# Kernel optimization log

Hardware: AMD Instinct MI355X
Metric: run time of the kernel (lower is better)

## Reference

```python
import jax
import jax.numpy as jnp
from jax import lax
import numpy as np

D_MODEL = 1024
BATCH = 8
SEQ = 8192
DEPTH = 2

GLA_HEADS = 4
GLA_DK = 64
GLA_DV = 128
GLA_GATE_RANK = 16
GLA_GATE_TEMP = 16.0
GLA_CHUNK = 64
NSA_HEADS = 8
NSA_KV_GROUPS = 2
NSA_HPG = NSA_HEADS // NSA_KV_GROUPS
NSA_DH = 64
NSA_CMP_BLOCK = 32
NSA_CMP_STRIDE = 16
NSA_CMP_HIDDEN = 128
NSA_SEL_BLOCK = 64
NSA_TOPN = 16
NSA_WINDOW = 512
NSA_QBLOCK = 128
NSA_BRANCHES = 3
SGU_WIDTH = 2 * D_MODEL
SGU_GROUPS = 8
SGU_CHUNK = 128
FFN_HIDDEN = 4 * D_MODEL
NORM_EPS = 1e-6
NEG_BIG = -1e30
POS_BIG = 1e30

EVEN_PROJ_SIZES = (GLA_HEADS * GLA_DK, GLA_HEADS * GLA_DK, GLA_HEADS * GLA_DV, GLA_GATE_RANK, GLA_HEADS * GLA_DV, NSA_HEADS * NSA_DH, NSA_KV_GROUPS * NSA_DH, NSA_KV_GROUPS * NSA_DH, NSA_KV_GROUPS * NSA_DH, NSA_KV_GROUPS * NSA_DH, NSA_KV_GROUPS * NSA_DH, NSA_KV_GROUPS * NSA_DH, NSA_HEADS * NSA_BRANCHES)
EVEN_PROJ_WIDTH = sum(EVEN_PROJ_SIZES)
EVEN_MIX_WIDTH = GLA_HEADS * GLA_DV + NSA_HEADS * NSA_DH


def _rms_norm(x, g):
    xf = x.astype(jnp.float32)
    y = xf * lax.rsqrt(jnp.mean(xf * xf, axis=-1, keepdims=True) + NORM_EPS)
    return (y * g).astype(x.dtype)


def _masked_softmax(s, mask):
    m = mask.astype(jnp.float32)
    s = jnp.where(mask, s, NEG_BIG)
    p = jnp.exp(s - jnp.max(s, axis=-1, keepdims=True)) * m
    return p / jnp.maximum(jnp.sum(p, axis=-1, keepdims=True), 1e-30)


def _squared_relu_mlp(x, w1, w2):
    h = jax.nn.relu(x @ w1)
    return (h * h) @ w2


def _gla(q, k, v, g_lr, r, w_gate, b_gate, norm_g):
    f32 = jnp.float32
    bsz, seq, _ = q.shape
    c = GLA_CHUNK
    nc = seq // c
    glog = jax.nn.log_sigmoid((g_lr @ w_gate + b_gate).astype(f32)) / GLA_GATE_TEMP

    def chunks(t, d):
        return t.astype(f32).reshape(bsz, nc, c, GLA_HEADS, d).transpose(0, 3, 1, 2, 4)

    qc = chunks(q, GLA_DK) * (GLA_DK ** -0.5)
    kc = chunks(k, GLA_DK)
    vc = chunks(v, GLA_DV)
    b = jnp.cumsum(chunks(glog, GLA_DK), axis=3)
    b_last = b[:, :, :, -1:, :]
    q_t = qc * jnp.exp(b)
    k_t = kc * jnp.exp(-b)
    k_end = kc * jnp.exp(b_last - b)
    causal = jnp.tril(jnp.ones((c, c), dtype=bool))
    a = jnp.where(causal, jnp.einsum('bhnid,bhnjd->bhnij', q_t, k_t), 0.0)
    o_intra = jnp.einsum('bhnij,bhnjv->bhniv', a, vc)
    ds = jnp.einsum('bhnjd,bhnjv->bhndv', k_end, vc)
    decay = jnp.exp(b_last[:, :, :, 0, :])

    def step(state, inp):
        dec, d = inp
        return dec[..., None] * state + d, state

    s0 = jnp.zeros((bsz, GLA_HEADS, GLA_DK, GLA_DV), f32)
    _, s_prev = lax.scan(step, s0, (jnp.moveaxis(decay, 2, 0), jnp.moveaxis(ds, 2, 0)))
    s_prev = jnp.moveaxis(s_prev, 0, 2)
    o = o_intra + jnp.einsum('bhnid,bhndv->bhniv', q_t, s_prev)
    o = o.transpose(0, 2, 3, 1, 4).reshape(bsz, seq, GLA_HEADS, GLA_DV)
    o = o * lax.rsqrt(jnp.mean(o * o, axis=-1, keepdims=True) + NORM_EPS) * norm_g
    o = o.reshape(bsz, seq, GLA_HEADS * GLA_DV) * jax.nn.silu(r.astype(f32))
    return o.astype(q.dtype)


def _nsa(q, kc, vc, ks, vs, kw, vw, gate_logits, cmp_pos, cmp_w1, cmp_w2):
    f32 = jnp.float32
    bsz, seq, _ = q.shape
    g_n, hpg, dh, qb_len, w = NSA_KV_GROUPS, NSA_HPG, NSA_DH, NSA_QBLOCK, NSA_WINDOW
    n_qb = seq // qb_len
    n_cmp = (seq - NSA_CMP_BLOCK) // NSA_CMP_STRIDE + 1
    n_sel = seq // NSA_SEL_BLOCK
    topn = min(NSA_TOPN, n_sel)
    scale = dh ** -0.5

    def kv_heads(t):
        return t.reshape(bsz, seq, g_n, dh)

    cmp_idx = jnp.arange(n_cmp)[:, None] * NSA_CMP_STRIDE + jnp.arange(NSA_CMP_BLOCK)[None, :]

    def compress(t, i):
        blocks = kv_heads(t)[:, cmp_idx] + cmp_pos[i][None, None, :, None, :]
        blocks = blocks.transpose(0, 3, 1, 2, 4).reshape(bsz, g_n, n_cmp, NSA_CMP_BLOCK * dh)
        return jax.nn.gelu(blocks @ cmp_w1[i]) @ cmp_w2[i]

    k_cmp = compress(kc, 0)
    v_cmp = compress(vc, 1)
    cmp_start = jnp.arange(n_cmp) * NSA_CMP_STRIDE
    cmp_end = cmp_start + NSA_CMP_BLOCK - 1
    sel_start = jnp.arange(n_sel) * NSA_SEL_BLOCK
    overlap = ((cmp_start[:, None] < sel_start[None, :] + NSA_SEL_BLOCK)
               & (cmp_start[:, None] + NSA_CMP_BLOCK > sel_start[None, :])).astype(f32)

    k_sel = kv_heads(ks).reshape(bsz, n_sel, NSA_SEL_BLOCK, g_n, dh).transpose(0, 3, 1, 2, 4)
    v_sel = kv_heads(vs).reshape(bsz, n_sel, NSA_SEL_BLOCK, g_n, dh).transpose(0, 3, 1, 2, 4)
    pad = ((0, 0), (0, 0), (w, 0), (0, 0))
    k_win = jnp.pad(kv_heads(kw).transpose(0, 2, 1, 3), pad)
    v_win = jnp.pad(kv_heads(vw).transpose(0, 2, 1, 3), pad)

    qb = (q * scale).reshape(bsz, n_qb, qb_len, g_n, hpg, dh).transpose(1, 0, 3, 4, 2, 5)
    gb = jax.nn.sigmoid(gate_logits.astype(f32)).reshape(bsz, n_qb, qb_len, g_n, hpg, NSA_BRANCHES)
    gb = gb.transpose(1, 0, 3, 4, 2, 5)
    b_ix = jnp.arange(bsz)[:, None, None, None]
    g_ix = jnp.arange(g_n)[None, :, None, None]
    within = jnp.arange(NSA_SEL_BLOCK)
    win_off = jnp.arange(qb_len + w)
    sel_j = jnp.arange(n_sel)

    def block(args):
        n, qn, gn = args
        t = n * qb_len + jnp.arange(qb_len)
        s_c = jnp.einsum('bghqd,bgcd->bghqc', qn, k_cmp).astype(f32)
        p_c = _masked_softmax(s_c, cmp_end[None, :] <= t[:, None])
        o_c = jnp.einsum('bghqc,bgcd->bghqd', p_c.astype(v_cmp.dtype), v_cmp)
        imp = jnp.einsum('bgqc,cj->bgqj', jnp.sum(p_c, axis=2), overlap)
        cur = t // NSA_SEL_BLOCK
        forced = (sel_j[None, :] == 0) | (sel_j[None, :] == cur[:, None]) | (sel_j[None, :] == cur[:, None] - 1)
        allowed = sel_start[None, :] <= t[:, None]
        score = jnp.where(forced, POS_BIG, jnp.where(allowed, imp, NEG_BIG))
        top_val, top_idx = lax.top_k(score, topn)
        blk_ok = top_val > 0.5 * NEG_BIG
        k_g = k_sel[b_ix, g_ix, top_idx]
        v_g = v_sel[b_ix, g_ix, top_idx]
        kpos = top_idx[..., None] * NSA_SEL_BLOCK + within
        ok = blk_ok[..., None] & (kpos <= t[None, None, :, None, None])
        s_s = jnp.einsum('bghqd,bgqnkd->bghqnk', qn, k_g).astype(f32)
        s_s = s_s.reshape(bsz, g_n, hpg, qb_len, topn * NSA_SEL_BLOCK)
        p_s = _masked_softmax(s_s, ok.reshape(bsz, g_n, 1, qb_len, topn * NSA_SEL_BLOCK))
        p_s = p_s.reshape(bsz, g_n, hpg, qb_len, topn, NSA_SEL_BLOCK).astype(v_g.dtype)
        o_s = jnp.einsum('bghqnk,bgqnkd->bghqd', p_s, v_g)
        k_w = lax.dynamic_slice_in_dim(k_win, n * qb_len, qb_len + w, axis=2)
        v_w = lax.dynamic_slice_in_dim(v_win, n * qb_len, qb_len + w, axis=2)
        kpos_w = n * qb_len - w + win_off
        ok_w = (kpos_w[None, :] >= 0) & (kpos_w[None, :] <= t[:, None]) & (kpos_w[None, :] > t[:, None] - w)
        s_w = jnp.einsum('bghqd,bgkd->bghqk', qn, k_w).astype(f32)
        p_w = _masked_softmax(s_w, ok_w)
        o_w = jnp.einsum('bghqk,bgkd->bghqd', p_w.astype(v_w.dtype), v_w)
        out = gn[..., 0:1] * o_c + gn[..., 1:2] * o_s + gn[..., 2:3] * o_w
        return out.astype(q.dtype)

    o = lax.map(block, (jnp.arange(n_qb), qb, gb))
    return o.transpose(1, 0, 4, 2, 3, 5).reshape(bsz, seq, NSA_HEADS * dh)


def _even_mixer(x, w_in, w_out, gla_w_gate, gla_b_gate, gla_norm, nsa_gate_b, nsa_cmp_pos, nsa_cmp_w1, nsa_cmp_w2):
    offsets = [int(o) for o in np.cumsum(EVEN_PROJ_SIZES)[:-1]]
    gq, gk, gv, glr, gr, nq, kc, vc, ks, vs, kw, vw, ng = jnp.split(x @ w_in, offsets, axis=-1)
    o_a = _gla(gq, gk, gv, glr, gr, gla_w_gate, gla_b_gate, gla_norm)
    o_b = _nsa(nq, kc, vc, ks, vs, kw, vw, ng + nsa_gate_b, nsa_cmp_pos, nsa_cmp_w1, nsa_cmp_w2)
    return jnp.concatenate([o_a, o_b], axis=-1) @ w_out


def _sgu_mixer(x, w_in, ln_g, ln_b, w_s, b_s, w_out):
    bsz, seq, _ = x.shape
    h = jax.nn.gelu(x @ w_in)
    u, v = jnp.split(h, 2, axis=-1)
    vf = v.astype(jnp.float32)
    mu = jnp.mean(vf, axis=-1, keepdims=True)
    var = jnp.mean((vf - mu) ** 2, axis=-1, keepdims=True)
    v = ((vf - mu) * lax.rsqrt(var + NORM_EPS) * ln_g + ln_b).astype(x.dtype)
    n_ch = seq // SGU_CHUNK
    v = v.reshape(bsz, n_ch, SGU_CHUNK, SGU_GROUPS, SGU_WIDTH // SGU_GROUPS)
    w_causal = jnp.where(jnp.tril(jnp.ones((SGU_CHUNK, SGU_CHUNK), dtype=bool)), w_s, 0.0)
    mixed = jnp.einsum('gts,bnsgc->bntgc', w_causal, v) + b_s.T[:, :, None]
    y = u * mixed.reshape(bsz, seq, SGU_WIDTH)
    return y @ w_out


def setup_inputs(seed: int = 0) -> dict:
    key = jax.random.key(seed)
    k = jax.random.split(key, 20)
    ne = (DEPTH + 1) // 2
    no = DEPTH // 2
    f32 = jnp.float32

    def normal(kk, shape):
        return jax.random.normal(kk, shape, f32)

    def dense(kk, shape, fan_in):
        return normal(kk, shape) * (fan_in ** -0.5)

    return {
        'x': normal(k[0], (BATCH, SEQ, D_MODEL)),
        'norm_g': 1.0 + 0.05 * normal(k[1], (DEPTH, 4, D_MODEL)),
        'ffn_w1': dense(k[2], (DEPTH, D_MODEL, FFN_HIDDEN), D_MODEL),
        'ffn_w2': dense(k[3], (DEPTH, FFN_HIDDEN, D_MODEL), FFN_HIDDEN),
        'e_w_in': dense(k[4], (ne, D_MODEL, EVEN_PROJ_WIDTH), D_MODEL),
        'e_w_out': dense(k[5], (ne, EVEN_MIX_WIDTH, D_MODEL), EVEN_MIX_WIDTH),
        'gla_w_gate': dense(k[6], (ne, GLA_GATE_RANK, GLA_HEADS * GLA_DK), GLA_GATE_RANK),
        'gla_b_gate': 0.1 * normal(k[7], (ne, GLA_HEADS * GLA_DK)),
        'gla_norm': 1.0 + 0.05 * normal(k[8], (ne, GLA_HEADS, GLA_DV)),
        'nsa_gate_b': 0.1 * normal(k[9], (ne, NSA_HEADS * NSA_BRANCHES)),
        'nsa_cmp_pos': 0.1 * normal(k[10], (ne, 2, NSA_CMP_BLOCK, NSA_DH)),
        'nsa_cmp_w1': dense(k[11], (ne, 2, NSA_CMP_BLOCK * NSA_DH, NSA_CMP_HIDDEN), NSA_CMP_BLOCK * NSA_DH),
        'nsa_cmp_w2': dense(k[12], (ne, 2, NSA_CMP_HIDDEN, NSA_DH), NSA_CMP_HIDDEN),
        'o_w_in': dense(k[13], (no, D_MODEL, 2 * SGU_WIDTH), D_MODEL),
        'o_ln_g': 1.0 + 0.05 * normal(k[14], (no, SGU_WIDTH)),
        'o_ln_b': 0.02 * normal(k[15], (no, SGU_WIDTH)),
        'o_w_s': dense(k[16], (no, SGU_GROUPS, SGU_CHUNK, SGU_CHUNK), SGU_CHUNK),
# ... rest of the reference not shown
```

## Files before the change

### kernel.hip

```cpp
#include <hip/hip_runtime.h>
#include <hip/hip_cooperative_groups.h>
#include <cstdio>
namespace cg = cooperative_groups;

#ifndef MEGA
#define MEGA 1
#endif

typedef unsigned short bf16_t;
typedef short bf16x8 __attribute__((ext_vector_type(8)));
typedef short s16x4 __attribute__((ext_vector_type(4)));
typedef float f32x16 __attribute__((ext_vector_type(16)));
typedef float f32v2 __attribute__((ext_vector_type(2)));
typedef __bf16 bf16v2 __attribute__((ext_vector_type(2)));
typedef unsigned u32x4 __attribute__((ext_vector_type(4)));
typedef unsigned u32x2 __attribute__((ext_vector_type(2)));
#define DI __device__ __forceinline__
DI int tid_opaque() { int t = threadIdx.x; asm volatile("" : "+v"(t)); return t; }
#define TIDX tid_opaque()

constexpr int T_TOK = 65536, SEQ = 8192, DM = 1024;
constexpr int PW = 3072;
constexpr int C_GQ = 0, C_GK = 256, C_GV = 512, C_GLR = 1024, C_GR = 1040, C_NQ = 1552, C_KC = 2064, C_VC = 2192,
              C_KS = 2320, C_VS = 2448, C_KW = 2576, C_VW = 2704, C_NG = 2832;
// ... 543 lines not shown
  const bf16_t* src = proj + ((size_t)b * SEQ + cc * 16) * PW + (br ? C_VC : C_KC) + g * 64 + kb * 8;
  f32x16 acc[4];
#pragma unroll
  for (int i = 0; i < 4; ++i) acc[i] = zero16();
#pragma unroll 1
  for (int ks = 0; ks < 128; ++ks) {
    const int l = ks >> 2, dh0 = (ks & 3) * 16;
    const bf16x8 bf = *(const bf16x8*)(src + (size_t)l * PW + dh0);
#pragma unroll
    for (int ht = 0; ht < 4; ++ht) {
      const bf16x8 af = *(const bf16x8*)(w1T + (size_t)(ht * 32 + l32) * 2048 + ks * 16 + kb * 8);
      acc[ht] = mfma(af, bf, acc[ht]);
    }
  }
#pragma unroll
  for (int ht = 0; ht < 4; ++ht)
#pragma unroll
    for (int r = 0; r < 16; ++r) acc[ht][r] = gelu_tanh(acc[ht][r] + bias1[ht * 32 + crow(r, kb)]);
  f32x16 o[2]; o[0] = zero16(); o[1] = zero16();
#pragma unroll
  for (int ht = 0; ht < 4; ++ht)
#pragma unroll
    for (int s = 0; s < 2; ++s) {
      const bf16x8 hf = pack8(acc[ht][8 * s], acc[ht][8 * s + 1], acc[ht][8 * s + 2], acc[ht][8 * s + 3], acc[ht][8 * s + 4], acc[ht][8 * s + 5], acc[ht][8 * s + 6], acc[ht][8 * s + 7]);
#pragma unroll
      for (int dt = 0; dt < 2; ++dt) {
        const bf16x8 wf = ld2x4(w2T + (size_t)(dt * 32 + l32) * 128 + ht * 32 + 16 * s + 4 * kb);
        o[dt] = mfma(wf, hf, o[dt]);
      }
    }
  if (c < 511) {
    if (br == 0) {
      bf16_t* dst = (bf16_t*)(P.ws + R_KCMP) + ((size_t)(b * 2 + g) * 512 + c) * 64;
#pragma unroll
      for (int dt = 0; dt < 2; ++dt)
#pragma unroll
        for (int gq = 0; gq < 4; ++gq) {
          u32x2 u; u[0] = pk2(o[dt][gq * 4], o[dt][gq * 4 + 1]); u[1] = pk2(o[dt][gq * 4 + 2], o[dt][gq * 4 + 3]);
          *(u32x2*)(dst + dt * 32 + 8 * gq + 4 * kb) = u;
        }
    } else {
      bf16_t* dst = (bf16_t*)(P.ws + R_VCMPT) + (size_t)(b * 2 + g) * 64 * 512 + c;
#pragma unroll
      for (int dt = 0; dt < 2; ++dt)
#pragma unroll
        for (int r = 0; r < 16; ++r) dst[(size_t)(dt * 32 + crow(r, kb)) * 512] = f2bf(o[dt][r]);
    }
  }
}

DI void nsa_transpose_v(const Params& P) {
  const bf16_t* proj = (const bf16_t*)(P.ws + R1);
  const int total = 2 * 8 * 2 * 1024 * 64;
  for (int u = blockIdx.x * blockDim.x + TIDX; u < total; u += gridDim.x * blockDim.x) {
    const int dh = u & 63; int rest = u >> 6; const int t8 = rest & 1023; rest >>= 10;
    const int g = rest & 1, b = (rest >> 1) & 7, which = rest >> 4;
    const bf16_t* src = proj + ((size_t)b * SEQ + t8 * 8) * PW + (which ? C_VW : C_VS) + g * 64 + dh;
    bf16_t v[8];
#pragma unroll
    for (int j = 0; j < 8; ++j) v[j] = src[(size_t)j * PW];
    u32x4 o;
#pragma unroll
    for (int j = 0; j < 4; ++j) o[j] = (unsigned)v[2 * j] | ((unsigned)v[2 * j + 1] << 16);
    bf16_t* dst = (bf16_t*)(P.ws + (which ? R_VWT : R_VST)) + ((size_t)(b * 2 + g) * 64 + dh) * SEQ + t8 * 8;
    *(u32x4*)dst = o;
  }
}

DI f32x16 qk_tile(const bf16_t* krow, const bf16x8 (&qf)[4]) {
  f32x16 s = zero16();
#pragma unroll
  for (int i = 0; i < 4; ++i) { const bf16x8 kf = *(const bf16x8*)(krow + i * 16); s = mfma(kf, qf[i], s); }
  return s;
}

DI float half_max(float x) {
  const auto r = __builtin_amdgcn_permlane32_swap(__float_as_uint(x), __float_as_uint(x), false, false);
  return fmaxf(__uint_as_float(r[0]), __uint_as_float(r[1]));
}
DI float half_sum(float x) {
  const auto r = __builtin_amdgcn_permlane32_swap(__float_as_uint(x), __float_as_uint(x), false, false);
  return __uint_as_float(r[0]) + __uint_as_float(r[1]);
}
struct KVFrag { bf16x8 k[4]; };
DI void kv_load(KVFrag& f, const bf16_t* krow) {
#pragma unroll
  for (int i = 0; i < 4; ++i) f.k[i] = *(const bf16x8*)(krow + i * 16);
}
template <bool EDGE>
DI void attn_step(const KVFrag& f, const bf16_t* vt0, const bf16x8 (&qf)[4], int k0, int tq, int lo, bool bit, int kb,
                  f32x16& o0, f32x16& o1, float& m, float& l) {
  constexpr float CS = 0.125f * 1.4426950408889634f;
  bf16x8 vf[4];
  vf[0] = ld2x4(vt0 + k0); vf[1] = ld2x4(vt0 + k0 + 16);
  vf[2] = ld2x4(vt0 + (size_t)32 * SEQ + k0); vf[3] = ld2x4(vt0 + (size_t)32 * SEQ + k0 + 16);
  f32x16 s = zero16();
#pragma unroll
  for (int i = 0; i < 4; ++i) s = mfma(f.k[i], qf[i], s);
  float tmax = -1e30f;
  if (EDGE) {
#pragma unroll
    for (int r = 0; r < 16; ++r) {
      const int key = k0 + crow(r, kb);
      const bool vd = (key <= tq) && (key > lo);
      s[r] = vd ? s[r] * CS : -1e30f;
      tmax = fmaxf(tmax, s[r]);
    }
  } else {
#pragma unroll
    for (int r = 0; r < 16; ++r) tmax = fmaxf(tmax, s[r]);
    tmax *= CS;
  }
  tmax = bit ? tmax : -1e30f;
  tmax = half_max(tmax);
  if (__ballot(tmax > m) != 0ull) {
    const float mn = fmaxf(m, tmax);
    const float alpha = __builtin_amdgcn_exp2f(m - mn);
    l *= alpha; m = mn;
#pragma unroll
    for (int r = 0; r < 16; ++r) { o0[r] *= alpha; o1[r] *= alpha; }
  }
  const bool live = bit && (m > -5e29f);
  float ps = 0.f;
#pragma unroll
  for (int r = 0; r < 16; ++r) {
    const float e = EDGE ? __builtin_amdgcn_exp2f(s[r] - m) : __builtin_amdgcn_exp2f(__builtin_fmaf(s[r], CS, -m));
    s[r] = live ? e : 0.f;
    ps += s[r];
  }
  l += ps;
#pragma unroll
  for (int sI = 0; sI < 2; ++sI) {
    const bf16x8 pf = pack8(s[8 * sI], s[8 * sI + 1], s[8 * sI + 2], s[8 * sI + 3], s[8 * sI + 4], s[8 * sI + 5], s[8 * sI + 6], s[8 * sI + 7]);
    o0 = mfma(vf[sI], pf, o0); o1 = mfma(vf[2 + sI], pf, o1);
  }
}

template <bool EDGE>
DI void attn_step_lds(const bf16_t* sKt, const bf16_t* sVt, const bf16x8 (&qf)[4], int k0, int tq, int lo, bool bit, int l32, int kb,
                      f32x16& o0, f32x16& o1, float& m, float& l) {
  constexpr float CS = 0.125f * 1.4426950408889634f;
  bf16x8 vf[4];
  f32x16 s = zero16();
#pragma unroll
  for (int i = 0; i < 4; ++i) { const bf16x8 kf = *(const bf16x8*)(sKt + l32 * 72 + i * 16 + kb * 8); s = mfma(kf, qf[i], s); }
  vf[0] = ld2x4(sVt + l32 * 72 + 4 * kb); vf[1] = ld2x4(sVt + l32 * 72 + 16 + 4 * kb);
  vf[2] = ld2x4(sVt + (32 + l32) * 72 + 4 * kb); vf[3] = ld2x4(sVt + (32 + l32) * 72 + 16 + 4 * kb);
  float tmax = -1e30f;
  if (EDGE) {
#pragma unroll
    for (int r = 0; r < 16; ++r) {
      const int key = k0 + crow(r, kb);
      const bool vd = (key <= tq) && (key > lo);
      s[r] = vd ? s[r] * CS : -1e30f;
      tmax = fmaxf(tmax, s[r]);
    }
  } else {
#pragma unroll
    for (int r = 0; r < 16; ++r) tmax = fmaxf(tmax, s[r]);
    tmax *= CS;
  }
  tmax = bit ? tmax : -1e30f;
  tmax = half_max(tmax);
  if (__ballot(tmax > m) != 0ull) {
    const float mn = fmaxf(m, tmax);
    const float alpha = __builtin_amdgcn_exp2f(m - mn);
    l *= alpha; m = mn;
#pragma unroll
    for (int r = 0; r < 16; ++r) { o0[r] *= alpha; o1[r] *= alpha; }
  }
  const bool live = bit && (m > -5e29f);
  float ps = 0.f;
#pragma unroll
  for (int r = 0; r < 16; ++r) {
    const float e = EDGE ? __builtin_amdgcn_exp2f(s[r] - m) : __builtin_amdgcn_exp2f(__builtin_fmaf(s[r], CS, -m));
    s[r] = live ? e : 0.f;
    ps += s[r];
  }
  l += ps;
#pragma unroll
  for (int sI = 0; sI < 2; ++sI) {
    const bf16x8 pf = pack8(s[8 * sI], s[8 * sI + 1], s[8 * sI + 2], s[8 * sI + 3], s[8 * sI + 4], s[8 * sI + 5], s[8 * sI + 6], s[8 * sI + 7]);
    o0 = mfma(vf[sI], pf, o0); o1 = mfma(vf[2 + sI], pf, o1);
  }
}

template <bool WIN>
DI void nsa_branch(const bf16_t* kbase, const bf16_t* vtb, char* smem, int st0, int st1, int qt, int tq, const bf16x8 (&qf)[4],
                   unsigned mk0, unsigned mk1, unsigned mk2, unsigned mk3, f32x16& o0, f32x16& o1, float& m, float& l) {
  const int tid = TIDX, lane = tid & 63, l32 = lane & 31, kb = lane >> 5;
  const int srow = tid >> 3, schunk = (tid & 7) * 8;
  const bf16_t* kg = kbase + (size_t)srow * PW + schunk;
  const bf16_t* vg = vtb + (size_t)srow * SEQ + schunk;
  const int soff = (srow * 72 + schunk) * 2;
  u32x4 rk = *(const u32x4*)(kg + (size_t)st0 * 64 * PW), rv = *(const u32x4*)(vg + st0 * 64);
  *(u32x4*)(smem + soff) = rk; *(u32x4*)(smem + 9216 + soff) = rv;
  __syncthreads();
  for (int st = st0; st <= st1; ++st) {
    const int cur = (st - st0) & 1;
    if (st < st1) { rk = *(const u32x4*)(kg + (size_t)(st + 1) * 64 * PW); rv = *(const u32x4*)(vg + (st + 1) * 64); }
    const bf16_t* bK = (const bf16_t*)(smem + cur * 18432);
    const bf16_t* bV = (const bf16_t*)(smem + cur * 18432 + 9216);
    bool bit = true;
    if (!WIN) { const unsigned mw = st < 32 ? mk0 : (st < 64 ? mk1 : (st < 96 ? mk2 : mk3)); bit = (mw >> (st & 31)) & 1u; }
    const bool any = WIN ? true : (__ballot(bit) != 0ull);
#pragma unroll
    for (int tt = 0; tt < 2; ++tt) {
      const int kt = 2 * st + tt;
      const bool in_range = WIN ? (kt <= qt && kt >= qt - 16) : (kt <= qt);
      if (in_range && any) {
        const bool edge = WIN ? (kt == qt || kt == qt - 16) : (kt == qt);
        if (edge) attn_step_lds<true>(bK + tt * 32 * 72, bV + tt * 32, qf, kt * 32, tq, WIN ? tq - 512 : -1, bit, l32, kb, o0, o1, m, l);
        else attn_step_lds<false>(bK + tt * 32 * 72, bV + tt * 32, qf, kt * 32, tq, WIN ? tq - 512 : -1, bit, l32, kb, o0, o1, m, l);
      }
    }
    if (st < st1) { *(u32x4*)(smem + (cur ^ 1) * 18432 + soff) = rk; *(u32x4*)(smem + (cur ^ 1) * 18432 + 9216 + soff) = rv; }
    __syncthreads();
  }
}

DI void nsa_block(const Params& P, int b, int g, int qb, char* smem) {
  const int wv = __builtin_amdgcn_readfirstlane(TIDX >> 6);
  const int qt = qb * 8 + wv;
  float* imp = (float*)smem + wv * 4096;
  const bf16_t* proj = (const bf16_t*)(P.ws + R1);
  bf16_t* mix = (bf16_t*)(P.ws + R3);
  const int lane = TIDX & 63, l32 = lane & 31, kb = lane >> 5;
  const int t0 = qt * 32, tq = t0 + l32;
  const size_t tokq = (size_t)b * SEQ + tq;
  const bf16_t* qrow = proj + tokq * PW;
  const bf16_t* kcmp = (const bf16_t*)(P.ws + R_KCMP) + (size_t)(b * 2 + g) * 512 * 64;
  const bf16_t* vcmpT = (const bf16_t*)(P.ws + R_VCMPT) + (size_t)(b * 2 + g) * 64 * 512;
  for (int i = lane; i < 4096; i += 64) imp[i] = 0.f;
  const int nct = (qt >> 4) + 1;
  for (int hh = 0; hh < 4; ++hh) {
    const int head = g * 4 + hh;
    bf16x8 qf[4];
#pragma unroll
    for (int i = 0; i < 4; ++i) qf[i] = *(const bf16x8*)(qrow + C_NQ + head * 64 + i * 16 + kb * 8);
    float m = -1e30f, l = 0.f;
    for (int ct = 0; ct < nct; ++ct) {
      f32x16 s = qk_tile(kcmp + (size_t)(ct * 32 + l32) * 64 + kb * 8, qf);
      float tmax = -1e30f;
#pragma unroll
      for (int r = 0; r < 16; ++r) {
        const int c = ct * 32 + crow(r, kb);
        const bool vd = (c * 16 + 31 <= tq);
        s[r] = vd ? s[r] * 0.125f : -1e30f;
        tmax = fmaxf(tmax, s[r]);
      }
      const float mn = fmaxf(m, tmax);
      float ps = 0.f;
#pragma unroll
      for (int r = 0; r < 16; ++r) ps += (s[r] > -5e29f) ? __expf(s[r] - mn) : 0.f;
      l = l * __expf(m - mn) + ps; m = mn;
    }
    const float mo = __shfl_xor(m, 32), lo_ = __shfl_xor(l, 32);
    const float M = fmaxf(m, mo);
    const float L = l * __expf(m - M) + lo_ * __expf(mo - M);
    const float invL = 1.f / fmaxf(L, 1e-30f);
    f32x16 o0 = zero16(), o1 = zero16();
    float carry = 0.f;
    for (int ct = 0; ct < nct; ++ct) {
      f32x16 s = qk_tile(kcmp + (size_t)(ct * 32 + l32) * 64 + kb * 8, qf);
#pragma unroll
      for (int r = 0; r < 16; ++r) {
        const int c = ct * 32 + crow(r, kb);
        const bool vd = (c * 16 + 31 <= tq);
        s[r] = vd ? __expf(s[r] * 0.125f - M) * invL : 0.f;
      }
      float y[4];
#pragma unroll
      for (int gi = 0; gi < 4; ++gi) y[gi] = __shfl_xor(s[4 * gi + 3], 32);
#pragma unroll
      for (int gi = 0; gi < 4; ++gi) {
        const float s4 = (s[4 * gi] + s[4 * gi + 1]) + (s[4 * gi + 2] + s[4 * gi + 3]);
        const float extra = kb ? y[gi] : (gi == 0 ? carry : y[gi > 0 ? gi - 1 : 0]);
        const int j = ct * 8 + 2 * gi + kb;
        imp[j * 32 + l32] += s4 + extra;
      }
      carry = y[3];
#pragma unroll
      for (int sI = 0; sI < 2; ++sI) {
        const bf16x8 pf = pack8(s[8 * sI], s[8 * sI + 1], s[8 * sI + 2], s[8 * sI + 3], s[8 * sI + 4], s[8 * sI + 5], s[8 * sI + 6], s[8 * sI + 7]);
        const bf16x8 va = ld2x4(vcmpT + (size_t)(l32)*512 + ct * 32 + 16 * sI + 4 * kb);
        const bf16x8 vb = ld2x4(vcmpT + (size_t)(32 + l32) * 512 + ct * 32 + 16 * sI + 4 * kb);
        o0 = mfma(va, pf, o0); o1 = mfma(vb, pf, o1);
      }
    }
    const float g0 = sigmoidf_(bf2f(qrow[C_NG + head * 3 + 0]) + P.nsa_gate_b[head * 3 + 0]);
#pragma unroll
    for (int gq = 0; gq < 4; ++gq) {
      u32x2 u0, u1;
      u0[0] = pk2(g0 * o0[gq * 4], g0 * o0[gq * 4 + 1]); u0[1] = pk2(g0 * o0[gq * 4 + 2], g0 * o0[gq * 4 + 3]);
      u1[0] = pk2(g0 * o1[gq * 4], g0 * o1[gq * 4 + 1]); u1[1] = pk2(g0 * o1[gq * 4 + 2], g0 * o1[gq * 4 + 3]);
      *(u32x2*)(mix + tokq * DM + 512 + head * 64 + 8 * gq + 4 * kb) = u0;
      *(u32x2*)(mix + tokq * DM + 512 + head * 64 + 32 + 8 * gq + 4 * kb) = u1;
    }
  }
  asm volatile("s_waitcnt lgkmcnt(0)" ::: "memory");
  __builtin_amdgcn_wave_barrier();
  unsigned mk0 = 0, mk1 = 0, mk2 = 0, mk3 = 0;
  for (int q = 0; q < 32; ++q) {
    const int tqq = t0 + q, cur = tqq >> 6;
    const float v0 = imp[lane * 32 + q], v1 = imp[(lane + 64) * 32 + q];
    const int j0 = lane, j1 = lane + 64;
    const float s0 = (j0 == 0 || j0 == cur || j0 == cur - 1) ? 1e30f : (j0 <= cur ? v0 : -1e30f);
    const float s1 = (j1 == cur || j1 == cur - 1) ? 1e30f : (j1 <= cur ? v1 : -1e30f);
    int c0 = 0, c1 = 0;
#pragma unroll
    for (int k = 0; k < 64; ++k) {
      const float a0 = __int_as_float(__builtin_amdgcn_readlane(__float_as_int(s0), k));
      const float a1 = __int_as_float(__builtin_amdgcn_readlane(__float_as_int(s1), k));
      c0 += ((a0 > s0) || (a0 == s0 && k < lane)) ? 1 : 0;
      c0 += (a1 > s0) ? 1 : 0;
      c1 += (a0 >= s1) ? 1 : 0;
      c1 += ((a1 > s1) || (a1 == s1 && k < lane)) ? 1 : 0;
    }
    const bool sel0 = (s0 > -5e29f) && (c0 < 16);
    const bool sel1 = (s1 > -5e29f) && (c1 < 16);
    const unsigned long long blo = __ballot(sel0), bhi = __ballot(sel1);
    if (l32 == q) { mk0 = (unsigned)blo; mk1 = (unsigned)(blo >> 32); mk2 = (unsigned)bhi; mk3 = (unsigned)(bhi >> 32); }
  }
  asm volatile("" ::: "memory");
  __syncthreads();
  const bf16_t* ksel = proj + (size_t)b * SEQ * PW + C_KS + g * 64;
  const bf16_t* kwin = proj + (size_t)b * SEQ * PW + C_KW + g * 64;
  const bf16_t* vsT = (const bf16_t*)(P.ws + R_VST) + (size_t)(b * 2 + g) * 64 * SEQ;
  const bf16_t* vwT = (const bf16_t*)(P.ws + R_VWT) + (size_t)(b * 2 + g) * 64 * SEQ;
  const int st1 = 4 * qb + 3, wst0 = qb > 2 ? 4 * qb - 8 : 0;
  for (int hh = 0; hh < 4; ++hh) {
    const int head = g * 4 + hh;
    bf16x8 qf[4];
#pragma unroll
    for (int i = 0; i < 4; ++i) qf[i] = *(const bf16x8*)(qrow + C_NQ + head * 64 + i * 16 + kb * 8);
    f32x16 a0 = zero16(), a1 = zero16(); float m = -1e30f, l = 0.f;
    nsa_branch<false>(ksel, vsT, smem, 0, st1, qt, tq, qf, mk0, mk1, mk2, mk3, a0, a1, m, l);
    float lt = half_sum(l);
    const float g1 = sigmoidf_(bf2f(qrow[C_NG + head * 3 + 1]) + P.nsa_gate_b[head * 3 + 1]);
    const float f1 = g1 / fmaxf(lt, 1e-30f);
#pragma unroll
    for (int gq = 0; gq < 4; ++gq) {
      bf16_t* d0 = mix + tokq * DM + 512 + head * 64 + 8 * gq + 4 * kb;
      bf16_t* d1 = d0 + 32;
      const u32x2 p0 = *(const u32x2*)d0, p1 = *(const u32x2*)d1;
      u32x2 u0, u1;
      u0[0] = pk2(bflo(p0[0]) + f1 * a0[gq * 4], bfhi(p0[0]) + f1 * a0[gq * 4 + 1]);
      u0[1] = pk2(bflo(p0[1]) + f1 * a0[gq * 4 + 2], bfhi(p0[1]) + f1 * a0[gq * 4 + 3]);
      u1[0] = pk2(bflo(p1[0]) + f1 * a1[gq * 4], bfhi(p1[0]) + f1 * a1[gq * 4 + 1]);
      u1[1] = pk2(bflo(p1[1]) + f1 * a1[gq * 4 + 2], bfhi(p1[1]) + f1 * a1[gq * 4 + 3]);
      *(u32x2*)d0 = u0; *(u32x2*)d1 = u1;
    }
    a0 = zero16(); a1 = zero16(); m = -1e30f; l = 0.f;
    nsa_branch<true>(kwin, vwT, smem, wst0, st1, qt, tq, qf, 0u, 0u, 0u, 0u, a0, a1, m, l);
    lt = half_sum(l);
    const float g2 = sigmoidf_(bf2f(qrow[C_NG + head * 3 + 2]) + P.nsa_gate_b[head * 3 + 2]);
    const float f2 = g2 / fmaxf(lt, 1e-30f);
#pragma unroll
    for (int gq = 0; gq < 4; ++gq) {
      bf16_t* d0 = mix + tokq * DM + 512 + head * 64 + 8 * gq + 4 * kb;
      bf16_t* d1 = d0 + 32;
      const u32x2 p0 = *(const u32x2*)d0, p1 = *(const u32x2*)d1;
      u32x2 u0, u1;
      u0[0] = pk2(bflo(p0[0]) + f2 * a0[gq * 4], bfhi(p0[0]) + f2 * a0[gq * 4 + 1]);
      u0[1] = pk2(bflo(p0[1]) + f2 * a0[gq * 4 + 2], bfhi(p0[1]) + f2 * a0[gq * 4 + 3]);
      u1[0] = pk2(bflo(p1[0]) + f2 * a1[gq * 4], bfhi(p1[0]) + f2 * a1[gq * 4 + 1]);
      u1[1] = pk2(bflo(p1[1]) + f2 * a1[gq * 4 + 2], bfhi(p1[1]) + f2 * a1[gq * 4 + 3]);
      *(u32x2*)d0 = u0; *(u32x2*)d1 = u1;
    }
  }
}

DI s16x4 lds_tr(const char* p) { return __builtin_amdgcn_ds_read_tr16_b64_v4i16((__attribute__((address_space(3))) s16x4*)p); }
DI void sgu_item(const Params& P, int item, char* smem) {
  const bf16_t* H = (const bf16_t*)(P.ws + R1);
  bf16_t* Y = (bf16_t*)P.out;
  float* smu = (float*)smem; float* srs = smu + 128; float* sc1 = srs + 128; float* srw = sc1 + 128;
  bf16_t* sW = (bf16_t*)(smem + 2048);
  char* sV = smem + 2048 + 34816;
  const int tid = TIDX, lane = tid & 63, wave = __builtin_amdgcn_readfirstlane(tid >> 6), l32 = lane & 31, kb = lane >> 5;
  const size_t tok0 = (size_t)item * 128;
#pragma unroll 1
  for (int tb = 0; tb < 16; tb += 4) {
    u32x4 uu[4][4];
#pragma unroll
    for (int a = 0; a < 4; ++a)
#pragma unroll
      for (int k = 0; k < 4; ++k) uu[a][k] = *(const u32x4*)(H + (tok0 + wave * 16 + tb + a) * 4096 + 2048 + k * 512 + lane * 8);
#pragma unroll
    for (int a = 0; a < 4; ++a) {
      float sm = 0.f, s2 = 0.f;
#pragma unroll
      for (int k = 0; k < 4; ++k)
#pragma unroll
        for (int e = 0; e < 4; ++e) { const float x0 = bflo(uu[a][k][e]), x1 = bfhi(uu[a][k][e]); sm += x0 + x1; s2 += x0 * x0 + x1 * x1; }
      sm = wave_sum(sm); s2 = wave_sum(s2);
      const float mu = sm * (1.f / 2048.f);
      const float var = fmaxf(s2 * (1.f / 2048.f) - mu * mu, 0.f);
      if (lane == 0) { smu[wave * 16 + tb + a] = mu; srs[wave * 16 + tb + a] = rsqrtf(var + EPS); }
    }
  }
  __syncthreads();
  const int srow = tid >> 5, schunk = tid & 31;
#pragma unroll 1
  for (int g = 0; g < 8; ++g) {
    u32x4 vreg[8], ureg[8];
#pragma unroll
    for (int i = 0; i < 8; ++i) {
      const bf16_t* hp = H + (tok0 + srow + 16 * i) * 4096 + g * 256 + schunk * 8;
      vreg[i] = *(const u32x4*)(hp + 2048);
      ureg[i] = *(const u32x4*)hp;
    }
    {
      const int t = tid >> 2, qr = tid & 3;
      const float* wrow = P.o_w_s + ((size_t)g * 128 + t) * 128 + qr * 32;
      float c1 = 0.f, rw = 0.f;
#pragma unroll 1
      for (int c8 = 0; c8 < 4; ++c8) {
        const float4 f0 = *(const float4*)(wrow + c8 * 8), f1 = *(const float4*)(wrow + c8 * 8 + 4);
        float wv[8] = {f0.x, f0.y, f0.z, f0.w, f1.x, f1.y, f1.z, f1.w};
        float ov[8];
#pragma unroll
        for (int e = 0; e < 8; ++e) {
          const int sx = qr * 32 + c8 * 8 + e;
          const float w = (sx <= t) ? wv[e] : 0.f;
          rw += w;
          const float wp = bf2f(f2bf(w * srs[sx]));
          c1 += wp * smu[sx];
          ov[e] = wp;
        }
        u32x4 o; o[0] = pk2(ov[0], ov[1]); o[1] = pk2(ov[2], ov[3]); o[2] = pk2(ov[4], ov[5]); o[3] = pk2(ov[6], ov[7]);
        *(u32x4*)(sW + t * 136 + qr * 32 + c8 * 8) = o;
      }
      c1 += __shfl_xor(c1, 1); rw += __shfl_xor(rw, 1);
      c1 += __shfl_xor(c1, 2); rw += __shfl_xor(rw, 2);
      if (qr == 0) { sc1[t] = c1; srw[t] = rw; }
    }
#pragma unroll
    for (int i = 0; i < 8; ++i) *(u32x4*)(sV + (srow + 16 * i) * 544 + schunk * 16) = vreg[i];
    __syncthreads();
    const int tt = wave & 3, chh = wave >> 2;
    f32x16 acc[4];
#pragma unroll
    for (int c = 0; c < 4; ++c) acc[c] = zero16();
    {
      const int i16 = lane & 15, q = i16 >> 2, p = i16 & 3, gc = (lane >> 4) & 1;
      const char* vb = sV + (8 * kb + q) * 544 + (chh * 128 + gc * 16 + 4 * p) * 2;
      const bf16_t* wb = sW + (tt * 32 + l32) * 136 + kb * 8;
      const int nks = 2 * (tt + 1);
      for (int ks = 0; ks < nks; ++ks) {
        const bf16x8 wf = *(const bf16x8*)(wb + ks * 16);
#pragma unroll
        for (int c = 0; c < 4; ++c) {
          const s16x4 lo = lds_tr(vb + ks * 16 * 544 + c * 64);
          const s16x4 hi = lds_tr(vb + (ks * 16 + 4) * 544 + c * 64);
          const bf16x8 vf = __builtin_shufflevector(lo, hi, 0, 1, 2, 3, 4, 5, 6, 7);
          acc[c] = mfma(vf, wf, acc[c]);
        }
      }
    }
    __syncthreads();
    {
      const int t = tt * 32 + l32;
      const float c1 = sc1[t], rw = srw[t], bs = P.o_b_s[g * 128 + t];
#pragma unroll
      for (int c = 0; c < 4; ++c)
#pragma unroll
        for (int gq = 0; gq < 4; ++gq) {
          const int chl = (chh * 4 + c) * 32 + 8 * gq + 4 * kb;
          const float4 lg = *(const float4*)(P.o_ln_g + g * 256 + chl), lb = *(const float4*)(P.o_ln_b + g * 256 + chl);
          const float m0 = lg.x * (acc[c][gq * 4 + 0] - c1) + lb.x * rw + bs;
          const float m1 = lg.y * (acc[c][gq * 4 + 1] - c1) + lb.y * rw + bs;
          const float m2 = lg.z * (acc[c][gq * 4 + 2] - c1) + lb.z * rw + bs;
          const float m3 = lg.w * (acc[c][gq * 4 + 3] - c1) + lb.w * rw + bs;
          u32x2 o; o[0] = pk2(m0, m1); o[1] = pk2(m2, m3);
          *(u32x2*)(sV + t * 520 + chl * 2) = o;
        }
    }
    __syncthreads();
#pragma unroll
    for (int i = 0; i < 8; ++i) {
      const char* mp = sV + (srow + 16 * i) * 520 + schunk * 16;
      const u32x2 ma = *(const u32x2*)mp, mb = *(const u32x2*)(mp + 8);
      const u32x4 uu = ureg[i];
      u32x4 o;
      o[0] = pk2(bflo(uu[0]) * bflo(ma[0]), bfhi(uu[0]) * bfhi(ma[0]));
      o[1] = pk2(bflo(uu[1]) * bflo(ma[1]), bfhi(uu[1]) * bfhi(ma[1]));
      o[2] = pk2(bflo(uu[2]) * bflo(mb[0]), bfhi(uu[2]) * bfhi(mb[0]));
      o[3] = pk2(bflo(uu[3]) * bflo(mb[1]), bfhi(uu[3]) * bfhi(mb[1]));
      *(u32x4*)(Y + (tok0 + srow + 16 * i) * 2048 + g * 256 + schunk * 8) = o;
    }
    __syncthreads();
  }
}

constexpr int NPHASE = 17;
DI void run_phase(const Params& P, int ph, char* smem) {
  char* ws = P.ws;
  bf16_t* r1 = (bf16_t*)(ws + R1); bf16_t* r2 = (bf16_t*)(ws + R2); bf16_t* r3 = (bf16_t*)(ws + R3); bf16_t* r4 = (bf16_t*)(ws + R4);
  unsigned* cnt = (unsigned*)(ws + W_CNT);
  const int lane = TIDX & 63, wave = TIDX >> 6, half = TIDX >> 8;
  char* hsmem = smem + half * 65536;
  switch (ph) {
    case 0: phase_prep(P); break;
    case 1: gemm_run<0>(r2, (const bf16_t*)(ws + W_EIN), PW, 1024, r1, PW, smem); break;
    case 2: {
      nsa_transpose_v(P);
      if (blockIdx.x < 64) nsa_compress_task(P, blockIdx.x * WPB + wave);
      volatile int* s_item = (volatile int*)(smem + LDS_BYTES - 16);
      for (;;) {
        __syncthreads();
        if (TIDX == 0) *s_item = (int)atomicAdd(cnt + 0, 1u);
        __syncthreads();
        const int pair = *s_item;
        if (pair >= 2048) break;
        gla_p1_item(P, pair * 2 + half, hsmem);
      }
    } break;
    case 3: gla_scan(P);
    case 30: {
      volatile int* s_item = (volatile int*)(smem + 131072);
      for (;;) {
        __syncthreads();
        if (TIDX == 0) *s_item = (int)atomicAdd(cnt + 1, 1u);
        __syncthreads();
        const int it = *s_item;
        if (it >= 512) break;
        nsa_block(P, (it & 15) >> 1, it & 1, 31 - (it >> 4), smem);
      }
    } break;
    case 4:
      for (int item = blockIdx.x * 2 + half; item < 4096; item += gridDim.x * 2) gla_p3_item(P, item, hsmem);
      break;
    case 5: gemm_run<0>(r3, (const bf16_t*)(ws + W_EOUT), 1024, 1024, r4, 1024, smem); break;
    case 6: resnorm_rows<true, false>(r4, P.x, nullptr, nullptr, r3, P.norm_g + 1 * 1024, P.norm_g + 2 * 1024, r2); break;
    case 7: gemm_run<1>(r2, (const bf16_t*)(ws + W_FFN1_0), 4096, 1024, r1, 4096, smem); break;
    case 8: gemm_run<0>(r1, (const bf16_t*)(ws + W_FFN2_0), 1024, 4096, r4, 1024, smem); break;
    case 9: resnorm_rows<false, false>(r4, nullptr, r3, nullptr, r3, P.norm_g + 3 * 1024, P.norm_g + 4 * 1024, r2); break;
    case 10: gemm_run<2>(r2, (const bf16_t*)(ws + W_OIN), 4096, 1024, r1, 4096, smem); break;
    case 11:
      for (int item = blockIdx.x; item < 512; item += gridDim.x) sgu_item(P, item, smem);
      break;
    case 12: gemm_run<0>((const bf16_t*)P.out, (const bf16_t*)(ws + W_OOUT), 1024, 2048, r4, 1024, smem); break;
    case 13: resnorm_rows<false, false>(r4, nullptr, r3, nullptr, r3, P.norm_g + 5 * 1024, P.norm_g + 6 * 1024, r2); break;
    case 14: gemm_run<1>(r2, (const bf16_t*)(ws + W_FFN1_1), 4096, 1024, r1, 4096, smem); break;
    case 15: gemm_run<0>(r1, (const bf16_t*)(ws + W_FFN2_1), 1024, 4096, r4, 1024, smem); break;
    case 16: resnorm_rows<false, true>(r4, nullptr, r3, P.out, nullptr, P.norm_g + 7 * 1024, nullptr, nullptr); break;
    default: break;
  }
}

#if !MEGA
extern __shared__ __attribute__((aligned(16))) unsigned char lds_dyn[];
__global__ void __launch_bounds__(NTHR, 2) k_phase(Params P, int ph) {
  char* smem = (char*)lds_dyn;
  run_phase(P, ph, smem);
}
#endif

#if MEGA
extern __shared__ __attribute__((aligned(16))) unsigned char lds_dyn[];
__global__ void __launch_bounds__(NTHR, 2) k_mega(Params P) {
  char* smem = (char*)lds_dyn;
  cg::grid_group grid = cg::this_grid();
#ifndef PROBE
#define PROBE 0
#endif
#define GEMM_PH(n) run_phase(P, n, smem); grid.sync(); if (PROBE == 1) { run_phase(P, n, smem); grid.sync(); }
  run_phase(P, 0, smem); grid.sync();
  if (PROBE == 3) { run_phase(P, 0, smem); grid.sync(); }
  GEMM_PH(1)
  run_phase(P, 2, smem); grid.sync();
  if (PROBE == 4) { if (blockIdx.x == 0 && TIDX == 0) ((unsigned*)(P.ws + W_CNT))[0] = 0u; grid.sync(); run_phase(P, 2, smem); grid.sync(); }
  run_phase(P, 3, smem); grid.sync();
  if (PROBE == 2) {
    if (blockIdx.x == 0 && TIDX == 0) ((unsigned*)(P.ws + W_CNT))[1] = 0u;
    grid.sync();
    run_phase(P, 30, smem); grid.sync();
  }
  run_phase(P, 4, smem); grid.sync();
  if (PROBE == 5) { run_phase(P, 4, smem); grid.sync(); }
  GEMM_PH(5)
  run_phase(P, 6, smem); grid.sync();
  if (PROBE == 6) { run_phase(P, 6, smem); grid.sync(); run_phase(P, 6, smem); grid.sync(); run_phase(P, 6, smem); grid.sync(); }
  GEMM_PH(7)
  GEMM_PH(8)
  run_phase(P, 9, smem); grid.sync();
  GEMM_PH(10)
  run_phase(P, 11, smem); grid.sync();
  if (PROBE == 7) { run_phase(P, 11, smem); grid.sync(); }
// ... 42 lines not shown
```

Before: 6.524 ms.

## Process NSA heads in pairs sharing K/V tiles; read V via LDS transpose

The NSA selected and sliding-window branches now handle two query heads per pass over the staged K/V tiles, halving the number of K/V tile loads and barriers per query block. V is now staged directly from the projection buffer in row-major form and read with ds_read_tr16 transposing LDS loads, so the separate V-transpose step in phase 2 is removed. In exchange, each thread keeps two heads of accumulators live, which raises register pressure and may lower occupancy.

```diff
diff --git a/kernel.hip b/kernel.hip
--- a/kernel.hip
+++ b/kernel.hip
@@ -649,21 +649,11 @@
   const auto r = __builtin_amdgcn_permlane32_swap(__float_as_uint(x), __float_as_uint(x), false, false);
   return __uint_as_float(r[0]) + __uint_as_float(r[1]);
 }
-struct KVFrag { bf16x8 k[4]; };
-DI void kv_load(KVFrag& f, const bf16_t* krow) {
-#pragma unroll
-  for (int i = 0; i < 4; ++i) f.k[i] = *(const bf16x8*)(krow + i * 16);
-}
+DI s16x4 lds_tr(const char* p) { return __builtin_amdgcn_ds_read_tr16_b64_v4i16((__attribute__((address_space(3))) s16x4*)p); }
+
 template <bool EDGE>
-DI void attn_step(const KVFrag& f, const bf16_t* vt0, const bf16x8 (&qf)[4], int k0, int tq, int lo, bool bit, int kb,
-                  f32x16& o0, f32x16& o1, float& m, float& l) {
+DI void softmax_tile(f32x16& s, int k0, int tq, int lo, bool bit, int kb, f32x16& o0, f32x16& o1, float& m, float& l) {
   constexpr float CS = 0.125f * 1.4426950408889634f;
-  bf16x8 vf[4];
-  vf[0] = ld2x4(vt0 + k0); vf[1] = ld2x4(vt0 + k0 + 16);
-  vf[2] = ld2x4(vt0 + (size_t)32 * SEQ + k0); vf[3] = ld2x4(vt0 + (size_t)32 * SEQ + k0 + 16);
-  f32x16 s = zero16();
-#pragma unroll
-  for (int i = 0; i < 4; ++i) s = mfma(f.k[i], qf[i], s);
   float tmax = -1e30f;
   if (EDGE) {
 #pragma unroll
@@ -696,78 +686,56 @@
     ps += s[r];
   }
   l += ps;
+}
+
+struct HeadAcc { f32x16 o0, o1; float m, l; };
+
+template <bool EDGE>
+DI void attn_step2(const bf16_t* sKt, const char* sVt, const bf16x8 (&qa)[4], const bf16x8 (&qb)[4], int k0, int tq, int lo, bool bit,
+                   int lane, HeadAcc& A, HeadAcc& B) {
+  const int l32 = lane & 31, kb = lane >> 5, i16 = lane & 15, q = i16 >> 2, p = i16 & 3, gc = (lane >> 4) & 1;
+  f32x16 sa = zero16(), sb = zero16();
+#pragma unroll
+  for (int i = 0; i < 4; ++i) {
+    const bf16x8 kf = *(const bf16x8*)(sKt + l32 * 72 + i * 16 + kb * 8);
+    sa = mfma(kf, qa[i], sa); sb = mfma(kf, qb[i], sb);
+  }
+  bf16x8 vf[2][2];
+#pragma unroll
+  for (int dt = 0; dt < 2; ++dt)
+#pragma unroll
+    for (int sI = 0; sI < 2; ++sI) {
+      const char* vp = sVt + (16 * sI + 4 * kb + q) * 144 + (dt * 32 + gc * 16 + 4 * p) * 2;
+      const s16x4 lo4 = lds_tr(vp), hi4 = lds_tr(vp + 8 * 144);
+      vf[dt][sI] = __builtin_shufflevector(lo4, hi4, 0, 1, 2, 3, 4, 5, 6, 7);
+    }
+  softmax_tile<EDGE>(sa, k0, tq, lo, bit, kb, A.o0, A.o1, A.m, A.l);
+  softmax_tile<EDGE>(sb, k0, tq, lo, bit, kb, B.o0, B.o1, B.m, B.l);
 #pragma unroll
   for (int sI = 0; sI < 2; ++sI) {
-    const bf16x8 pf = pack8(s[8 * sI], s[8 * sI + 1], s[8 * sI + 2], s[8 * sI + 3], s[8 * sI + 4], s[8 * sI + 5], s[8 * sI + 6], s[8 * sI + 7]);
-    o0 = mfma(vf[sI], pf, o0); o1 = mfma(vf[2 + sI], pf, o1);
-  }
-}
-
-template <bool EDGE>
-DI void attn_step_lds(const bf16_t* sKt, const bf16_t* sVt, const bf16x8 (&qf)[4], int k0, int tq, int lo, bool bit, int l32, int kb,
-                      f32x16& o0, f32x16& o1, float& m, float& l) {
-  constexpr float CS = 0.125f * 1.4426950408889634f;
-  bf16x8 vf[4];
-  f32x16 s = zero16();
-#pragma unroll
-  for (int i = 0; i < 4; ++i) { const bf16x8 kf = *(const bf16x8*)(sKt + l32 * 72 + i * 16 + kb * 8); s = mfma(kf, qf[i], s); }
-  vf[0] = ld2x4(sVt + l32 * 72 + 4 * kb); vf[1] = ld2x4(sVt + l32 * 72 + 16 + 4 * kb);
-  vf[2] = ld2x4(sVt + (32 + l32) * 72 + 4 * kb); vf[3] = ld2x4(sVt + (32 + l32) * 72 + 16 + 4 * kb);
-  float tmax = -1e30f;
-  if (EDGE) {
-#pragma unroll
-    for (int r = 0; r < 16; ++r) {
-      const int key = k0 + crow(r, kb);
-      const bool vd = (key <= tq) && (key > lo);
-      s[r] = vd ? s[r] * CS : -1e30f;
-      tmax = fmaxf(tmax, s[r]);
-    }
-  } else {
-#pragma unroll
-    for (int r = 0; r < 16; ++r) tmax = fmaxf(tmax, s[r]);
-    tmax *= CS;
-  }
-  tmax = bit ? tmax : -1e30f;
-  tmax = half_max(tmax);
-  if (__ballot(tmax > m) != 0ull) {
-    const float mn = fmaxf(m, tmax);
-    const float alpha = __builtin_amdgcn_exp2f(m - mn);
-    l *= alpha; m = mn;
-#pragma unroll
-    for (int r = 0; r < 16; ++r) { o0[r] *= alpha; o1[r] *= alpha; }
-  }
-  const bool live = bit && (m > -5e29f);
-  float ps = 0.f;
-#pragma unroll
-  for (int r = 0; r < 16; ++r) {
-    const float e = EDGE ? __builtin_amdgcn_exp2f(s[r] - m) : __builtin_amdgcn_exp2f(__builtin_fmaf(s[r], CS, -m));
-    s[r] = live ? e : 0.f;
-    ps += s[r];
-  }
-  l += ps;
-#pragma unroll
-  for (int sI = 0; sI < 2; ++sI) {
-    const bf16x8 pf = pack8(s[8 * sI], s[8 * sI + 1], s[8 * sI + 2], s[8 * sI + 3], s[8 * sI + 4], s[8 * sI + 5], s[8 * sI + 6], s[8 * sI + 7]);
-    o0 = mfma(vf[sI], pf, o0); o1 = mfma(vf[2 + sI], pf, o1);
+    const bf16x8 pa = pack8(sa[8 * sI], sa[8 * sI + 1], sa[8 * sI + 2], sa[8 * sI + 3], sa[8 * sI + 4], sa[8 * sI + 5], sa[8 * sI + 6], sa[8 * sI + 7]);
+    const bf16x8 pb = pack8(sb[8 * sI], sb[8 * sI + 1], sb[8 * sI + 2], sb[8 * sI + 3], sb[8 * sI + 4], sb[8 * sI + 5], sb[8 * sI + 6], sb[8 * sI + 7]);
+    A.o0 = mfma(vf[0][sI], pa, A.o0); A.o1 = mfma(vf[1][sI], pa, A.o1);
+    B.o0 = mfma(vf[0][sI], pb, B.o0); B.o1 = mfma(vf[1][sI], pb, B.o1);
   }
 }
 
 template <bool WIN>
-DI void nsa_branch(const bf16_t* kbase, const bf16_t* vtb, char* smem, int st0, int st1, int qt, int tq, const bf16x8 (&qf)[4],
-                   unsigned mk0, unsigned mk1, unsigned mk2, unsigned mk3, f32x16& o0, f32x16& o1, float& m, float& l) {
-  const int tid = TIDX, lane = tid & 63, l32 = lane & 31, kb = lane >> 5;
+DI void nsa_branch2(const bf16_t* kbase, const bf16_t* vbase, char* smem, int st0, int st1, int qt, int tq, const bf16x8 (&qa)[4],
+                    const bf16x8 (&qb)[4], unsigned mk0, unsigned mk1, unsigned mk2, unsigned mk3, HeadAcc& A, HeadAcc& B) {
+  const int tid = TIDX, lane = tid & 63;
   const int srow = tid >> 3, schunk = (tid & 7) * 8;
   const bf16_t* kg = kbase + (size_t)srow * PW + schunk;
-  const bf16_t* vg = vtb + (size_t)srow * SEQ + schunk;
+  const bf16_t* vg = vbase + (size_t)srow * PW + schunk;
   const int soff = (srow * 72 + schunk) * 2;
-  u32x4 rk = *(const u32x4*)(kg + (size_t)st0 * 64 * PW), rv = *(const u32x4*)(vg + st0 * 64);
+  u32x4 rk = *(const u32x4*)(kg + (size_t)st0 * 64 * PW), rv = *(const u32x4*)(vg + (size_t)st0 * 64 * PW);
   *(u32x4*)(smem + soff) = rk; *(u32x4*)(smem + 9216 + soff) = rv;
   __syncthreads();
   for (int st = st0; st <= st1; ++st) {
     const int cur = (st - st0) & 1;
-    if (st < st1) { rk = *(const u32x4*)(kg + (size_t)(st + 1) * 64 * PW); rv = *(const u32x4*)(vg + (st + 1) * 64); }
+    if (st < st1) { rk = *(const u32x4*)(kg + (size_t)(st + 1) * 64 * PW); rv = *(const u32x4*)(vg + (size_t)(st + 1) * 64 * PW); }
     const bf16_t* bK = (const bf16_t*)(smem + cur * 18432);
-    const bf16_t* bV = (const bf16_t*)(smem + cur * 18432 + 9216);
+    const char* bV = smem + cur * 18432 + 9216;
     bool bit = true;
     if (!WIN) { const unsigned mw = st < 32 ? mk0 : (st < 64 ? mk1 : (st < 96 ? mk2 : mk3)); bit = (mw >> (st & 31)) & 1u; }
     const bool any = WIN ? true : (__ballot(bit) != 0ull);
@@ -777,12 +745,27 @@
       const bool in_range = WIN ? (kt <= qt && kt >= qt - 16) : (kt <= qt);
       if (in_range && any) {
         const bool edge = WIN ? (kt == qt || kt == qt - 16) : (kt == qt);
-        if (edge) attn_step_lds<true>(bK + tt * 32 * 72, bV + tt * 32, qf, kt * 32, tq, WIN ? tq - 512 : -1, bit, l32, kb, o0, o1, m, l);
-        else attn_step_lds<false>(bK + tt * 32 * 72, bV + tt * 32, qf, kt * 32, tq, WIN ? tq - 512 : -1, bit, l32, kb, o0, o1, m, l);
+        if (edge) attn_step2<true>(bK + tt * 32 * 72, bV + tt * 32 * 144, qa, qb, kt * 32, tq, WIN ? tq - 512 : -1, bit, lane, A, B);
+        else attn_step2<false>(bK + tt * 32 * 72, bV + tt * 32 * 144, qa, qb, kt * 32, tq, WIN ? tq - 512 : -1, bit, lane, A, B);
       }
     }
     if (st < st1) { *(u32x4*)(smem + (cur ^ 1) * 18432 + soff) = rk; *(u32x4*)(smem + (cur ^ 1) * 18432 + 9216 + soff) = rv; }
     __syncthreads();
+  }
+}
+
+DI void fold_partial(bf16_t* dst, float f, const f32x16& a0, const f32x16& a1, int kb) {
+#pragma unroll
+  for (int gq = 0; gq < 4; ++gq) {
+    bf16_t* d0 = dst + 8 * gq + 4 * kb;
+    bf16_t* d1 = d0 + 32;
+    const u32x2 p0 = *(const u32x2*)d0, p1 = *(const u32x2*)d1;
+    u32x2 u0, u1;
+    u0[0] = pk2(bflo(p0[0]) + f * a0[gq * 4], bfhi(p0[0]) + f * a0[gq * 4 + 1]);
+    u0[1] = pk2(bflo(p0[1]) + f * a0[gq * 4 + 2], bfhi(p0[1]) + f * a0[gq * 4 + 3]);
+    u1[0] = pk2(bflo(p1[0]) + f * a1[gq * 4], bfhi(p1[0]) + f * a1[gq * 4 + 1]);
+    u1[1] = pk2(bflo(p1[1]) + f * a1[gq * 4 + 2], bfhi(p1[1]) + f * a1[gq * 4 + 3]);
+    *(u32x2*)d0 = u0; *(u32x2*)d1 = u1;
   }
 }
 
@@ -892,53 +875,41 @@
   asm volatile("" ::: "memory");
   __syncthreads();
   const bf16_t* ksel = proj + (size_t)b * SEQ * PW + C_KS + g * 64;
+  const bf16_t* vsel = proj + (size_t)b * SEQ * PW + C_VS + g * 64;
   const bf16_t* kwin = proj + (size_t)b * SEQ * PW + C_KW + g * 64;
-  const bf16_t* vsT = (const bf16_t*)(P.ws + R_VST) + (size_t)(b * 2 + g) * 64 * SEQ;
-  const bf16_t* vwT = (const bf16_t*)(P.ws + R_VWT) + (size_t)(b * 2 + g) * 64 * SEQ;
+  const bf16_t* vwin = proj + (size_t)b * SEQ * PW + C_VW + g * 64;
   const int st1 = 4 * qb + 3, wst0 = qb > 2 ? 4 * qb - 8 : 0;
-  for (int hh = 0; hh < 4; ++hh) {
-    const int head = g * 4 + hh;
-    bf16x8 qf[4];
-#pragma unroll
-    for (int i = 0; i < 4; ++i) qf[i] = *(const bf16x8*)(qrow + C_NQ + head * 64 + i * 16 + kb * 8);
-    f32x16 a0 = zero16(), a1 = zero16(); float m = -1e30f, l = 0.f;
-    nsa_branch<false>(ksel, vsT, smem, 0, st1, qt, tq, qf, mk0, mk1, mk2, mk3, a0, a1, m, l);
-    float lt = half_sum(l);
-    const float g1 = sigmoidf_(bf2f(qrow[C_NG + head * 3 + 1]) + P.nsa_gate_b[head * 3 + 1]);
-    const float f1 = g1 / fmaxf(lt, 1e-30f);
-#pragma unroll
-    for (int gq = 0; gq < 4; ++gq) {
-      bf16_t* d0 = mix + tokq * DM + 512 + head * 64 + 8 * gq + 4 * kb;
-      bf16_t* d1 = d0 + 32;
-      const u32x2 p0 = *(const u32x2*)d0, p1 = *(const u32x2*)d1;
-      u32x2 u0, u1;
-      u0[0] = pk2(bflo(p0[0]) + f1 * a0[gq * 4], bfhi(p0[0]) + f1 * a0[gq * 4 + 1]);
-      u0[1] = pk2(bflo(p0[1]) + f1 * a0[gq * 4 + 2], bfhi(p0[1]) + f1 * a0[gq * 4 + 3]);
-      u1[0] = pk2(bflo(p1[0]) + f1 * a1[gq * 4], bfhi(p1[0]) + f1 * a1[gq * 4 + 1]);
-      u1[1] = pk2(bflo(p1[1]) + f1 * a1[gq * 4 + 2], bfhi(p1[1]) + f1 * a1[gq * 4 + 3]);
-      *(u32x2*)d0 = u0; *(u32x2*)d1 = u1;
-    }
-    a0 = zero16(); a1 = zero16(); m = -1e30f; l = 0.f;
-    nsa_branch<true>(kwin, vwT, smem, wst0, st1, qt, tq, qf, 0u, 0u, 0u, 0u, a0, a1, m, l);
-    lt = half_sum(l);
-    const float g2 = sigmoidf_(bf2f(qrow[C_NG + head * 3 + 2]) + P.nsa_gate_b[head * 3 + 2]);
-    const float f2 = g2 / fmaxf(lt, 1e-30f);
-#pragma unroll
-    for (int gq = 0; gq < 4; ++gq) {
-      bf16_t* d0 = mix + tokq * DM + 512 + head * 64 + 8 * gq + 4 * kb;
-      bf16_t* d1 = d0 + 32;
-      const u32x2 p0 = *(const u32x2*)d0, p1 = *(const u32x2*)d1;
-      u32x2 u0, u1;
-      u0[0] = pk2(bflo(p0[0]) + f2 * a0[gq * 4], bfhi(p0[0]) + f2 * a0[gq * 4 + 1]);
-      u0[1] = pk2(bflo(p0[1]) + f2 * a0[gq * 4 + 2], bfhi(p0[1]) + f2 * a0[gq * 4 + 3]);
-      u1[0] = pk2(bflo(p1[0]) + f2 * a1[gq * 4], bfhi(p1[0]) + f2 * a1[gq * 4 + 1]);
-      u1[1] = pk2(bflo(p1[1]) + f2 * a1[gq * 4 + 2], bfhi(p1[1]) + f2 * a1[gq * 4 + 3]);
-      *(u32x2*)d0 = u0; *(u32x2*)d1 = u1;
-    }
-  }
-}
-
-DI s16x4 lds_tr(const char* p) { return __builtin_amdgcn_ds_read_tr16_b64_v4i16((__attribute__((address_space(3))) s16x4*)p); }
+#pragma unroll 1
+  for (int hp = 0; hp < 2; ++hp) {
+    const int head = g * 4 + hp * 2;
+    bf16x8 qa[4], qb_[4];
+#pragma unroll
+    for (int i = 0; i < 4; ++i) {
+      qa[i] = *(const bf16x8*)(qrow + C_NQ + head * 64 + i * 16 + kb * 8);
+      qb_[i] = *(const bf16x8*)(qrow + C_NQ + (head + 1) * 64 + i * 16 + kb * 8);
+    }
+    bf16_t* dstA = mix + tokq * DM + 512 + head * 64;
+    bf16_t* dstB = dstA + 64;
+    HeadAcc A, B;
+    A.o0 = zero16(); A.o1 = zero16(); A.m = -1e30f; A.l = 0.f; B.o0 = zero16(); B.o1 = zero16(); B.m = -1e30f; B.l = 0.f;
+    nsa_branch2<false>(ksel, vsel, smem, 0, st1, qt, tq, qa, qb_, mk0, mk1, mk2, mk3, A, B);
+    {
+      const float gA = sigmoidf_(bf2f(qrow[C_NG + head * 3 + 1]) + P.nsa_gate_b[head * 3 + 1]);
+      const float gB = sigmoidf_(bf2f(qrow[C_NG + (head + 1) * 3 + 1]) + P.nsa_gate_b[(head + 1) * 3 + 1]);
+      fold_partial(dstA, gA / fmaxf(half_sum(A.l), 1e-30f), A.o0, A.o1, kb);
+      fold_partial(dstB, gB / fmaxf(half_sum(B.l), 1e-30f), B.o0, B.o1, kb);
+    }
+    A.o0 = zero16(); A.o1 = zero16(); A.m = -1e30f; A.l = 0.f; B.o0 = zero16(); B.o1 = zero16(); B.m = -1e30f; B.l = 0.f;
+    nsa_branch2<true>(kwin, vwin, smem, wst0, st1, qt, tq, qa, qb_, 0u, 0u, 0u, 0u, A, B);
+    {
+      const float gA = sigmoidf_(bf2f(qrow[C_NG + head * 3 + 2]) + P.nsa_gate_b[head * 3 + 2]);
+      const float gB = sigmoidf_(bf2f(qrow[C_NG + (head + 1) * 3 + 2]) + P.nsa_gate_b[(head + 1) * 3 + 2]);
+      fold_partial(dstA, gA / fmaxf(half_sum(A.l), 1e-30f), A.o0, A.o1, kb);
+      fold_partial(dstB, gB / fmaxf(half_sum(B.l), 1e-30f), B.o0, B.o1, kb);
+    }
+  }
+}
+
 DI void sgu_item(const Params& P, int item, char* smem) {
   const bf16_t* H = (const bf16_t*)(P.ws + R1);
   bf16_t* Y = (bf16_t*)P.out;
@@ -1072,7 +1043,6 @@
     case 0: phase_prep(P); break;
     case 1: gemm_run<0>(r2, (const bf16_t*)(ws + W_EIN), PW, 1024, r1, PW, smem); break;
     case 2: {
-      nsa_transpose_v(P);
       if (blockIdx.x < 64) nsa_compress_task(P, blockIdx.x * WPB + wave);
       volatile int* s_item = (volatile int*)(smem + LDS_BYTES - 16);
       for (;;) {
```

Result: faster. 6.295 ms (-3.5%).
